# Optimization experiments

Measured on AMD Instinct MI355X. Metric: run time of the kernel, lower is better.

## Reference

```python
import math
import jax, jax.numpy as jnp
from jax import lax

D_MODEL = 2048
BATCH = 1
SEQ = 16384
DEPTH = 4

HEAD_DIM = 128
N_HEADS_A = D_MODEL // HEAD_DIM
N_HEADS_B = D_MODEL // HEAD_DIM
N_KV_GROUPS = 4
HEADS_PER_GROUP = N_HEADS_B // N_KV_GROUPS
D_FF = 4 * D_MODEL
N_A_LAYERS = DEPTH // 2
N_B_LAYERS = DEPTH - N_A_LAYERS
Q_BLOCK = 128
CMP_BLOCK = 32
CMP_STRIDE = 16
CMP_HIDDEN = 256
SEL_BLOCK = 64
N_SELECTED = 16
SEL_RATIO = SEL_BLOCK // CMP_STRIDE
WINDOW = 512
N_BUCKETS = 32
REL_MAX_DIST = 2048
ALPHA = (2.0 * DEPTH) ** 0.25
BETA = (8.0 * DEPTH) ** -0.25
LN_EPS = 1e-5
FORCED_SCORE = 1e4
NEG_BIG = -1e30


def layer_norm(x, g, b):
    xf = x.astype(jnp.float32)
    mu = jnp.mean(xf, axis=-1, keepdims=True)
    var = jnp.mean(jnp.square(xf - mu), axis=-1, keepdims=True)
    y = (xf - mu) * lax.rsqrt(var + LN_EPS)
    return (y * g + b).astype(x.dtype)


def masked_softmax(logits, mask):
    logits = jnp.where(mask, logits, NEG_BIG)
    m = jnp.max(logits, axis=-1, keepdims=True)
    e = jnp.where(mask, jnp.exp(logits - m), 0.0)
    return e / jnp.maximum(jnp.sum(e, axis=-1, keepdims=True), 1e-30)


def rel_bucket(dist):
    n = jnp.maximum(dist, 0)
    exact = N_BUCKETS // 2
    nf = jnp.maximum(n, 1).astype(jnp.float32)
    large = exact + (jnp.log(nf / exact) / math.log(REL_MAX_DIST / exact) * (N_BUCKETS - exact)).astype(jnp.int32)
    large = jnp.minimum(large, N_BUCKETS - 1)
    return jnp.where(n < exact, n, large)


def sq_relu_mlp(x, w1, w2):
    return jnp.square(jax.nn.relu(x @ w1)) @ w2


def fox_attention(x, w_in, b_f, w_o):
    B, S, _ = x.shape
    H, dh = N_HEADS_A, HEAD_DIM
    proj = x @ w_in
    q = proj[..., :H * dh].reshape(B, S, H, dh).transpose(0, 2, 1, 3) * (dh ** -0.5)
    k = proj[..., H * dh:2 * H * dh].reshape(B, S, H, dh).transpose(0, 2, 1, 3)
    v = proj[..., 2 * H * dh:3 * H * dh].reshape(B, S, H, dh).transpose(0, 2, 1, 3)
    log_f = jax.nn.log_sigmoid((proj[..., 3 * H * dh:] + b_f).astype(jnp.float32))
    cum = jnp.cumsum(log_f, axis=1).transpose(0, 2, 1)
    key_pos = jnp.arange(S)

    def block(i):
        t0 = i * Q_BLOCK
        t = t0 + jnp.arange(Q_BLOCK)
        qb = lax.dynamic_slice_in_dim(q, t0, Q_BLOCK, axis=2)
        cb = lax.dynamic_slice_in_dim(cum, t0, Q_BLOCK, axis=2)
        logits = jnp.einsum('bhqd,bhkd->bhqk', qb, k).astype(jnp.float32) + (cb[..., :, None] - cum[..., None, :])
        p = masked_softmax(logits, key_pos[None, :] <= t[:, None])
        o = jnp.einsum('bhqk,bhkd->bqhd', p.astype(v.dtype), v)
        return o.reshape(B, Q_BLOCK, H * dh)

    out = lax.map(block, jnp.arange(S // Q_BLOCK))
    out = out.transpose(1, 0, 2, 3).reshape(B, S, H * dh)
    return out @ w_o


def compress_blocks(kv_raw, pos, w1, w2):
    B, G, S, dh = kv_raw.shape
    chunks = kv_raw.reshape(B, G, S // CMP_STRIDE, CMP_STRIDE, dh)
    blocks = jnp.concatenate([chunks[:, :, :-1], chunks[:, :, 1:]], axis=3) + pos
    flat = blocks.reshape(B, G, blocks.shape[2], CMP_BLOCK * dh)
    return jax.nn.gelu(flat @ w1) @ w2


def shared_kv(h, kv_w, cmp_pos_k, cmp_pos_v, cmp_k_w1, cmp_k_w2, cmp_v_w1, cmp_v_w2):
    B, S, _ = h.shape
    kv = (h @ kv_w).reshape(B, S, 6, N_KV_GROUPS, HEAD_DIM).transpose(2, 0, 3, 1, 4)
    k_cmp = compress_blocks(kv[0], cmp_pos_k, cmp_k_w1, cmp_k_w2)
    v_cmp = compress_blocks(kv[1], cmp_pos_v, cmp_v_w1, cmp_v_w2)
    return k_cmp, v_cmp, kv[2], kv[3], kv[4], kv[5]


def nsa_attention(x, w_in, w_o, rel_bias, k_cmp, v_cmp, k_sel, v_sel, k_win, v_win):
    B, S, _ = x.shape
    H, G, R, dh = N_HEADS_B, N_KV_GROUPS, HEADS_PER_GROUP, HEAD_DIM
    proj = x @ w_in
    q = proj[..., :H * dh].reshape(B, S, G, R, dh).transpose(0, 2, 3, 1, 4) * (dh ** -0.5)
    gates = jax.nn.sigmoid(proj[..., H * dh:].astype(jnp.float32)).reshape(B, S, H, 3).astype(x.dtype)
    n_cmp = k_cmp.shape[2]
    n_sel_blocks = S // SEL_BLOCK
    n_top = min(N_SELECTED, n_sel_blocks)
    table = rel_bias.T.reshape(G, R, N_BUCKETS)
    cmp_end = jnp.arange(n_cmp) * CMP_STRIDE + CMP_BLOCK - 1
    k_win_p = jnp.pad(k_win, ((0, 0), (0, 0), (WINDOW, 0), (0, 0)))
    v_win_p = jnp.pad(v_win, ((0, 0), (0, 0), (WINDOW, 0), (0, 0)))
    b_idx = jnp.arange(B)[:, None, None, None]
    g_idx = jnp.arange(G)[:, None, None, None][None]
    g_idx = g_idx.reshape(1, G, 1, 1)
    gi = jnp.arange(G).reshape(1, G, 1, 1, 1)
    ri = jnp.arange(R).reshape(1, 1, R, 1, 1)
    j_blk = jnp.arange(n_sel_blocks)

    def block(i):
        t0 = i * Q_BLOCK
        t = t0 + jnp.arange(Q_BLOCK)
        qb = lax.dynamic_slice_in_dim(q, t0, Q_BLOCK, axis=3)
        d_c = t[:, None] - cmp_end[None, :]
        lg = jnp.einsum('bgrqd,bgnd->bgrqn', qb, k_cmp).astype(jnp.float32) + table[:, :, rel_bucket(d_c)]
        p_cmp = masked_softmax(lg, d_c >= 0)
        o_cmp = jnp.einsum('bgrqn,bgnd->bgrqd', p_cmp.astype(v_cmp.dtype), v_cmp)
        imp = jnp.pad(jnp.sum(p_cmp, axis=2), ((0, 0), (0, 0), (0, 0), (1, 1)))
        imp_sel = imp[..., :-1].reshape(B, G, Q_BLOCK, n_sel_blocks, SEL_RATIO).sum(-1) + imp[..., SEL_RATIO::SEL_RATIO]
        blk_t = t // SEL_BLOCK
        forced = (j_blk[None, :] == 0) | (j_blk[None, :] == blk_t[:, None]) | (j_blk[None, :] == blk_t[:, None] - 1)
        valid = j_blk[None, :] <= blk_t[:, None]
        score = jnp.where(forced, FORCED_SCORE, jnp.where(valid, imp_sel, -1.0))
        _, top = lax.top_k(score, n_top)
        tok = (top[..., None] * SEL_BLOCK + jnp.arange(SEL_BLOCK)).reshape(B, G, Q_BLOCK, n_top * SEL_BLOCK)
        ks = k_sel[b_idx, g_idx, tok]
        vs = v_sel[b_idx, g_idx, tok]
        d_s = t[:, None] - tok
        lg = jnp.einsum('bgrqd,bgqld->bgrql', qb, ks).astype(jnp.float32) + table[gi, ri, rel_bucket(d_s)[:, :, None]]
        p = masked_softmax(lg, (d_s >= 0)[:, :, None])
        o_sel = jnp.einsum('bgrql,bgqld->bgrqd', p.astype(vs.dtype), vs)
        kw = lax.dynamic_slice_in_dim(k_win_p, t0, WINDOW + Q_BLOCK, axis=2)
        vw = lax.dynamic_slice_in_dim(v_win_p, t0, WINDOW + Q_BLOCK, axis=2)
        s = t0 - WINDOW + jnp.arange(WINDOW + Q_BLOCK)
        d_w = t[:, None] - s[None, :]
        mask_w = (s[None, :] >= 0) & (d_w >= 0) & (d_w < WINDOW)
        lg = jnp.einsum('bgrqd,bgkd->bgrqk', qb, kw).astype(jnp.float32) + table[:, :, rel_bucket(d_w)]
        p = masked_softmax(lg, mask_w)
        o_win = jnp.einsum('bgrqk,bgkd->bgrqd', p.astype(vw.dtype), vw)
        to_bqhd = lambda o: o.transpose(0, 3, 1, 2, 4).reshape(B, Q_BLOCK, H, dh)
        g = lax.dynamic_slice_in_dim(gates, t0, Q_BLOCK, axis=1)
        out = g[..., 0:1] * to_bqhd(o_cmp) + g[..., 1:2] * to_bqhd(o_sel) + g[..., 2:3] * to_bqhd(o_win)
        return out.reshape(B, Q_BLOCK, H * dh)

    out = lax.map(block, jnp.arange(S // Q_BLOCK))
    out = out.transpose(1, 0, 2, 3).reshape(B, S, H * dh)
    return out @ w_o


def setup_inputs(seed: int = 0) -> dict:
    key = jax.random.key(seed)
    ks = jax.random.split(key, 24)
    D, dh, G = D_MODEL, HEAD_DIM, N_KV_GROUPS
    nrm = lambda k, shape, scale: jax.random.normal(k, shape, jnp.float32) * scale
    x = nrm(ks[0], (BATCH, SEQ, D), 1.0)
    fox_w_in = jnp.concatenate([
        nrm(ks[1], (N_A_LAYERS, D, 2 * N_HEADS_A * dh), D ** -0.5),
        nrm(ks[2], (N_A_LAYERS, D, N_HEADS_A * dh), BETA * D ** -0.5),
        nrm(ks[3], (N_A_LAYERS, D, N_HEADS_A), D ** -0.5),
    ], axis=-1)
    fox_b_f = 2.0 + nrm(ks[4], (N_A_LAYERS, N_HEADS_A), 1.0)
    fox_w_o = nrm(ks[5], (N_A_LAYERS, D, D), BETA * D ** -0.5)
    nsa_w_in = nrm(ks[6], (N_B_LAYERS, D, N_HEADS_B * dh + 3 * N_HEADS_B), D ** -0.5)
    nsa_w_o = nrm(ks[7], (N_B_LAYERS, D, D), BETA * D ** -0.5)
    slot_scale = jnp.array([1.0, BETA, 1.0, BETA, 1.0, BETA], jnp.float32)[None, :, None]
    kv_w = (nrm(ks[8], (D, 6, G * dh), D ** -0.5) * slot_scale).reshape(D, 6 * G * dh)
    cmp_pos_k = nrm(ks[9], (CMP_BLOCK, dh), 0.1)
    cmp_pos_v = nrm(ks[10], (CMP_BLOCK, dh), 0.1)
    cmp_k_w1 = nrm(ks[11], (CMP_BLOCK * dh, CMP_HIDDEN), (CMP_BLOCK * dh) ** -0.5)
    cmp_k_w2 = nrm(ks[12], (CMP_HIDDEN, dh), CMP_HIDDEN ** -0.5)
    cmp_v_w1 = nrm(ks[13], (CMP_BLOCK * dh, CMP_HIDDEN), (CMP_BLOCK * dh) ** -0.5)
    cmp_v_w2 = nrm(ks[14], (CMP_HIDDEN, dh), CMP_HIDDEN ** -0.5)
    rel_bias = nrm(ks[15], (N_BUCKETS, N_HEADS_B), 0.5)
    mlp_w1 = nrm(ks[16], (DEPTH, D, D_FF), D ** -0.5)
    mlp_w2 = nrm(ks[17], (DEPTH, D_FF, D), BETA * D_FF ** -0.5)
    ln1_g = 1.0 + nrm(ks[18], (DEPTH, D), 0.02)
    ln1_b = nrm(ks[19], (DEPTH, D), 0.02)
    ln2_g = 1.0 + nrm(ks[20], (DEPTH, D), 0.02)
    ln2_b = nrm(ks[21], (DEPTH, D), 0.02)
    return {"x": x, "fox_w_in": fox_w_in, "fox_b_f": fox_b_f, "fox_w_o": fox_w_o,
            "nsa_w_in": nsa_w_in, "nsa_w_o": nsa_w_o, "kv_w": kv_w,
            "cmp_pos_k": cmp_pos_k, "cmp_pos_v": cmp_pos_v,
            "cmp_k_w1": cmp_k_w1, "cmp_k_w2": cmp_k_w2, "cmp_v_w1": cmp_v_w1, "cmp_v_w2": cmp_v_w2,
            "rel_bias": rel_bias, "mlp_w1": mlp_w1, "mlp_w2": mlp_w2,
            "ln1_g": ln1_g, "ln1_b": ln1_b, "ln2_g": ln2_g, "ln2_b": ln2_b}


def reference(x, fox_w_in, fox_b_f, fox_w_o, nsa_w_in, nsa_w_o, kv_w,
              cmp_pos_k, cmp_pos_v, cmp_k_w1, cmp_k_w2, cmp_v_w1, cmp_v_w2,
              rel_bias, mlp_w1, mlp_w2, ln1_g, ln1_b, ln2_g, ln2_b):
    h = x
    kv = None
    for layer in range(DEPTH):
        if layer < N_A_LAYERS:
            mix = fox_attention(h, fox_w_in[layer], fox_b_f[layer], fox_w_o[layer])
        else:
            b = layer - N_A_LAYERS
            mix = nsa_attention(h, nsa_w_in[b], nsa_w_o[b], rel_bias, *kv)
        h = layer_norm(ALPHA * h + mix, ln1_g[layer], ln1_b[layer])
        h = layer_norm(ALPHA * h + sq_relu_mlp(h, mlp_w1[layer], mlp_w2[layer]), ln2_g[layer], ln2_b[layer])
        if layer == N_A_LAYERS - 1:
            kv = shared_kv(h, kv_w, cmp_pos_k, cmp_pos_v, cmp_k_w1, cmp_k_w2, cmp_v_w1, cmp_v_w2)
    return h
```

## Files before the change

### kernel.hip

```cpp
#include <hip/hip_runtime.h>
#include <hip/hip_cooperative_groups.h>
#include <hip/hip_fp16.h>
#include <cstdio>
#include <cstdint>
namespace cg = cooperative_groups;
namespace pg8 {
#define PG8_LAS __attribute__((address_space(3)))
typedef unsigned short bf16_t;
typedef short bf16x8 __attribute__((ext_vector_type(8)));
typedef float f32x4 __attribute__((ext_vector_type(4)));
typedef unsigned u32x4 __attribute__((ext_vector_type(4)));
constexpr int BM = 256, BK = 64, HALF = 128, HTB = HALF * BK * 2  , STAGE_BYTES = 8 * HTB, NXCD = 8, WGM = 8;

__host__ __device__ __forceinline__ int lds_byte(int r, int c) { const int st = (r >> 4) * 2 + (c >> 5), rr = r & 15, cc = c & 31, ob = rr * 64 + cc * 2; return st * 1024 + (ob ^ (((ob >> 9) & 1) << 5)); }
__host__ __device__ __forceinline__ void stage_rc(int b, int& R, int& C) { const int st = b / 1024, sb = b % 1024, swz = sb ^ (((sb >> 9) & 1) << 5); R = (st >> 1) * 16 + swz / 64; C = (st & 1) * 32 + (swz % 64) / 2; }
__host__ __device__ __forceinline__ int perm32(int rho) { const int n = rho >> 4, i = rho & 15; return 8 * (i >> 2) + 4 * n + (i & 3); }

struct Unit { int pm, pn; };
struct Gemm { const bf16_t* A; const bf16_t* Bt; int M, N, K, lda, ldb; };

struct StaticOrder {
    int nM, nN, nwg, G, c;
    __host__ __device__ void init(int M, int N, int G_, int c_) { nM = M / BM; nN = N / BM; nwg = nM * nN; G = G_; c = c_; }
    __host__ __device__ bool next(int i, Unit& u) const {
// ... 595 lines not shown
                for (int r = 0; r < 16; ++r) { const int d0_ = dq - ((r & 3) + 8 * (r >> 2)), d1_ = d0_ - 32;
                    const unsigned i0 = (unsigned)d0_ < 2047u ? (unsigned)d0_ : 2047u, i1 = (unsigned)d1_ < 2047u ? (unsigned)d1_ : 2047u;
                    const float b0 = a.lut[i0], b1 = a.lut[i1];
                    p0[r] = (unsigned)d0_ < 512u ? p0[r] + b0 : NEG; p1[r] = (unsigned)d1_ < 512u ? p1[r] + b1 : NEG; }
            }
            if (MODE == 1) { (void)online_sm(p0, p1, m, l); }
            else if (MODE == 2) {
                const float mnL = -m * L2E;
#pragma unroll
                for (int r = 0; r < 16; ++r) { p0[r] = __builtin_amdgcn_exp2f(fmaf(p0[r], L2E, mnL)) * inv_l; p1[r] = __builtin_amdgcn_exp2f(fmaf(p1[r], L2E, mnL)) * inv_l; }
                float a0[4], a1[4], x0[4], x1[4];
#pragma unroll
                for (int i = 0; i < 4; ++i) { a0[i] = (p0[4 * i] + p0[4 * i + 1]) + (p0[4 * i + 2] + p0[4 * i + 3]); a1[i] = (p1[4 * i] + p1[4 * i + 1]) + (p1[4 * i + 2] + p1[4 * i + 3]);
                    x0[i] = __shfl_xor(p0[4 * i + 3], 32); x1[i] = __shfl_xor(p1[4 * i + 3], 32); }
                __half* ip = a.imp + 16 * j + hi;
#pragma unroll
                for (int i = 0; i < 4; ++i) { const float e0 = hi ? x0[i] : (i ? x0[i > 0 ? i - 1 : 0] : carry); const float e1 = hi ? x1[i] : (i ? x1[i > 0 ? i - 1 : 0] : x0[3]);
                    ip[2 * i] = __float2half(a0[i] + e0); ip[8 + 2 * i] = __float2half(a1[i] + e1); }
                carry = x1[3];
                bf16x8 pa0, pa1, pa2, pa3; p_to_frags(p0, p1, pa0, pa1, pa2, pa3);
                pv_tile(o, vb0 + buf * SHM_V, pa0, pa1, pa2, pa3);
            } else {
                const float alpha = online_sm(p0, p1, m, l);
                if (__any(alpha < 1.f)) { if (hi == 0) al_l[r32] = alpha; asm volatile("s_waitcnt lgkmcnt(0)" ::: "memory");
#pragma unroll
                    for (int d_ = 0; d_ < 4; ++d_)
#pragma unroll
                        for (int r = 0; r < 16; ++r) o[d_][r] *= al_l[crow(r, hi)]; }
                bf16x8 pa0, pa1, pa2, pa3; p_to_frags(p0, p1, pa0, pa1, pa2, pa3);
                pv_tile(o, vb0 + buf * SHM_V, pa0, pa1, pa2, pa3);
            }
        }
        if (j + 1 < a.j_hi) FL_WRITE(buf ^ 1);
        __syncthreads();
    }
#undef FL_LOAD
#undef FL_WRITE
}

__device__ __forceinline__ void fox_attn_phase(KP p, LAS unsigned char* lds, int layer) {
    const int wid = __builtin_amdgcn_readfirstlane(threadIdx.x >> 6);
    unsigned char* ws = p->ws;
    const bf16_t* Q = (const bf16_t*)(ws + WS_A); const bf16_t* K = Q + (size_t)S_ * DM; const bf16_t* V = K + (size_t)S_ * DM; bf16_t* O = (bf16_t*)(V + (size_t)S_ * DM);
    const float* cumall = (const float*)(ws + WS_CUM);
    const unsigned* nrm = (const unsigned*)(ws + WS_NRM) + layer * 32;
    LAS float* li_l = (LAS float*)(lds + L_WS) + wid * 64;
    LAS int* jl = (LAS int*)(lds + L_CK + 1024);
    for (int I = blockIdx.x; I < 1024; I += gridDim.x) {
        const int kk = I >> 8, qbi = (I >> 4) & 63, h = ((I & 15) + 5 * kk) & 15;
        const int c_ = qbi & 15; const int qb = kk == 0 ? 63 - c_ : (kk == 1 ? c_ : (kk == 2 ? 47 - c_ : 16 + c_));
        {
            int tid_ = threadIdx.x; asm volatile("" : "+v"(tid_));
            const int lane = tid_ & 63, r32 = lane & 31, hi = lane >> 5;
            const int t_w0 = qb * 256 + wid * 32, t_lane = t_w0 + r32;
            const float* cum = cumall + (size_t)h * S_;
            const float B2 = 2.f * sqrtf(__uint_as_float(nrm[h * 2]) * __uint_as_float(nrm[h * 2 + 1])) * 1.01f;
            const float T = cum[qb * 256] + 110.f + B2;
            __syncthreads();
            { const bool ok = (tid_ < qb * 4 + 4) && (cum[64 * (tid_ < 256 ? tid_ : 0) + 63] <= T);
              const unsigned long long bm = __ballot(ok);
              if (lane == 0) jl[wid] = bm ? wid * 64 + (__ffsll((long long)bm) - 1) : (1 << 30); }
            __syncthreads();
            int j_lo = jl[0];
#pragma unroll
            for (int w = 1; w < 8; ++w) j_lo = min(j_lo, jl[w]);
            j_lo = __builtin_amdgcn_readfirstlane(j_lo);
            if (j_lo > qb * 4) j_lo = qb * 4;
            bf16x8 qr[8];
#pragma unroll
            for (int d0 = 0; d0 < 8; ++d0) qr[d0] = *(const bf16x8*)(Q + (size_t)t_lane * DM + h * 128 + d0 * 16 + hi * 8);
            FL a; a.K = K + h * 128; a.V = V + h * 128; a.kstride = DM; a.vstride = DM; a.j_lo = j_lo; a.j_hi = qb * 4 + 4;
            a.cum = cum; a.cq = cum[t_lane]; a.t_lane = t_lane; a.t_w0 = t_w0; a.lut = nullptr; a.imp = nullptr;
            float m = -1e30f, l = 0.f; f32x16 o[4];
#pragma unroll
            for (int d_ = 0; d_ < 4; ++d_)
#pragma unroll
                for (int r = 0; r < 16; ++r) o[d_][r] = 0.f;
            flash_loop<0>(lds, a, qr, m, l, o, 0.f);
            if (hi == 0) li_l[r32] = l; asm volatile("s_waitcnt lgkmcnt(0)" ::: "memory");
            bf16_t* Ow = O + (size_t)t_w0 * DM + h * 128;
            int lo_ = 4 * hi * DM + r32; asm volatile("" : "+v"(lo_));
#pragma unroll
            for (int r = 0; r < 16; ++r) { const int orow = crow(r, hi); const float rli = __builtin_amdgcn_rcpf(li_l[orow]);
#pragma unroll
                for (int d0 = 0; d0 < 4; ++d0) { const float v = o[d0][r] * rli; const float vn = __shfl_xor(v, 1);
                    if ((r32 & 1) == 0) *(unsigned*)(Ow + (lo_ + ((r & 3) + 8 * (r >> 2)) * DM + d0 * 32)) = cvt_pk_bf16(v, vn); } }
        }
    }
}

__device__ __forceinline__ void nsa_attn_phase(KP p, LAS unsigned char* lds) {
    const int tid = threadIdx.x, wid = __builtin_amdgcn_readfirstlane(tid >> 6);
    unsigned char* ws = p->ws;
    const bf16_t* Q = (const bf16_t*)(ws + WS_A); bf16_t* attn = (bf16_t*)(ws + WS_A) + (size_t)S_ * DM; __half* imp = (__half*)(ws + WS_A + 128 * MiB);
    float* partial = (float*)(ws + WS_PRE); const float* gates = (const float*)(ws + WS_GATE);
    const bf16_t* kv = (const bf16_t*)(ws + WS_KV); const bf16_t* kc = (const bf16_t*)(ws + WS_KC); const bf16_t* vc = (const bf16_t*)(ws + WS_VC);
    const bf16_t* vt = (const bf16_t*)(ws + WS_VT); const bf16_t* kfr = (const bf16_t*)(ws + WS_KF); const float* lutg = (const float*)(ws + WS_LUT);
    LAS float* lut = (LAS float*)(lds + L_LUT);
    LAS float* li_l = (LAS float*)(lds + L_WS) + wid * 64;
    const float NEG = -__builtin_inff();
    int g_loaded = -1;
    for (int it = blockIdx.x; it < 1024; it += gridDim.x) {
        const int g = it & 3, tile = 2 * (it >> 3) + ((it >> 2) & 1);
        if (g != g_loaded) {
            __syncthreads();
            for (int i = tid; i < 4 * 2048; i += 512) lut[i] = lutg[g * 4 * 2048 + i];
            __syncthreads();
            g_loaded = g;
        }
        {
            const int t0 = tile * 64;
            {
                const int r = wid & 3, th = wid >> 2, h = g * 4 + r;
                int tid_ = threadIdx.x; asm volatile("" : "+v"(tid_));
                const int lane = tid_ & 63, r32 = lane & 31, hi = lane >> 5;
                const int t_w0 = t0 + 32 * th, t_lane = t_w0 + r32;
                bf16x8 qr[8];
#pragma unroll
                for (int d0 = 0; d0 < 8; ++d0) qr[d0] = *(const bf16x8*)(Q + (size_t)t_lane * DM + h * 128 + d0 * 16 + hi * 8);
                const float g0 = gates[(size_t)t_lane * 48 + h * 3 + 0], g2 = gates[(size_t)t_lane * 48 + h * 3 + 2];
                FL a; a.K = kc + (size_t)g * 1024 * 128; a.V = vc + (size_t)g * 1024 * 128; a.kstride = 128; a.vstride = 128; a.j_lo = 0; a.j_hi = (t0 / 16 + 2) / 64 + 1;
                a.cum = nullptr; a.cq = 0.f; a.t_lane = t_lane; a.t_w0 = t_w0; a.lut = lut + r * 2048; a.imp = imp + ((size_t)h * S_ + t_lane) * 256;
                float m = -1e30f, l = 0.f; f32x16 o[4];
#pragma unroll
                for (int d_ = 0; d_ < 4; ++d_)
#pragma unroll
                    for (int rr = 0; rr < 16; ++rr) o[d_][rr] = 0.f;
                flash_loop<1>(lds, a, qr, m, l, o, 0.f);
                const float inv_l = l > 0.f ? 1.f / l : 0.f;
                flash_loop<2>(lds, a, qr, m, l, o, inv_l);
                float* Pw = partial + (size_t)t_w0 * DM + h * 128;
                int lo_ = 4 * hi * DM + r32; asm volatile("" : "+v"(lo_));
                if (hi == 0) li_l[r32] = g0; asm volatile("s_waitcnt lgkmcnt(0)" ::: "memory");
#pragma unroll
                for (int rr = 0; rr < 16; ++rr) { const int orow = crow(rr, hi); const float f = li_l[orow];
#pragma unroll
                    for (int d0 = 0; d0 < 4; ++d0) Pw[lo_ + ((rr & 3) + 8 * (rr >> 2)) * DM + d0 * 32] = o[d0][rr] * f; }
                a.K = kv + 4 * 512 + g * 128; a.V = kv + 5 * 512 + g * 128; a.kstride = NKV; a.vstride = NKV; a.j_lo = tile >= 8 ? tile - 8 : 0; a.j_hi = tile + 1;
                m = -1e30f; l = 0.f;
#pragma unroll
                for (int d_ = 0; d_ < 4; ++d_)
#pragma unroll
                    for (int rr = 0; rr < 16; ++rr) o[d_][rr] = 0.f;
                flash_loop<3>(lds, a, qr, m, l, o, 0.f);
                asm volatile("s_waitcnt lgkmcnt(0)" ::: "memory");
                int lo2_ = 4 * hi * DM + r32; asm volatile("" : "+v"(lo2_));
                if (hi == 0) li_l[r32] = g2 * (l > 0.f ? 1.f / l : 0.f); asm volatile("s_waitcnt lgkmcnt(0)" ::: "memory");
#pragma unroll
                for (int rr = 0; rr < 16; ++rr) { const int orow = crow(rr, hi); const float f = li_l[orow];
#pragma unroll
                    for (int d0 = 0; d0 < 4; ++d0) { float* pp = Pw + (lo2_ + ((rr & 3) + 8 * (rr >> 2)) * DM + d0 * 32); *pp = *pp + o[d0][rr] * f; } }
            }
            __syncthreads();
            const int nf = tile >= 2 ? 3 : tile + 1;
            {
                int tid_ = threadIdx.x; asm volatile("" : "+v"(tid_));
#pragma nounroll
                for (int s_ = 0; s_ < nf; ++s_) { const int id = s_ == 0 ? 0 : (s_ == nf - 1 ? tile : tile - 1); const int base = s_ == 0 ? 0 : (s_ == 1 ? 32768 : L_END);
                    const u32x4* ks_ = (const u32x4*)(kfr + ((size_t)g * 256 + id) * 8192); const u32x4* vs_ = (const u32x4*)(vt + ((size_t)g * 256 + id) * 8192);
                    u32x4 tk[2], tv[2];
#pragma unroll
                    for (int i = 0; i < 2; ++i) { tk[i] = ks_[tid_ + 512 * i]; tv[i] = vs_[tid_ + 512 * i]; }
#pragma unroll
                    for (int i = 0; i < 2; ++i) { *(LAS u32x4*)(lds + base + (tid_ + 512 * i) * 16) = tk[i]; *(LAS u32x4*)(lds + base + 16384 + (tid_ + 512 * i) * 16) = tv[i]; } }
            }
            __syncthreads();
            {
#pragma nounroll
                for (int tt = 0; tt < 8; ++tt) {
                    int tid_ = threadIdx.x; asm volatile("" : "+v"(tid_));
                    const int lane = tid_ & 63;
                    const int n = lane & 15, kq = lane >> 4, hn = n & 3; const bool hv = n < 4;
                    const LAS float* lutn = lut + hn * 2048;
                    const int t = t0 + 8 * wid + tt; const int blk = tile;
                    float sc[4] = {0.f, 0.f, 0.f, 0.f};
#pragma unroll
                    for (int r = 0; r < 4; ++r) { const u32x2 raw = *(const u32x2*)(imp + ((size_t)(g * 4 + r) * S_ + t) * 256 + lane * 4);
                        sc[0] += __half2float(__ushort_as_half((unsigned short)(raw.x & 0xffffu))); sc[1] += __half2float(__ushort_as_half((unsigned short)(raw.x >> 16)));
                        sc[2] += __half2float(__ushort_as_half((unsigned short)(raw.y & 0xffffu))); sc[3] += __half2float(__ushort_as_half((unsigned short)(raw.y >> 16))); }
#pragma unroll
                    for (int e = 0; e < 4; ++e) { const int j = lane * 4 + e; const bool forced = (j == 0) | (j == blk) | (j == blk - 1);
                        sc[e] = forced ? 1e4f : (j <= blk ? sc[e] : -1.f); }
                    int mysel = -1;
#pragma nounroll
                    for (int k = 0; k < 16; ++k) {
                        float bv = sc[0]; int be = 0;
#pragma unroll
                        for (int e = 1; e < 4; ++e) if (sc[e] > bv) { bv = sc[e]; be = e; }
                        const float wmax = wave_max_fast(bv);
                        if (wmax < 0.f) break;
                        const unsigned long long msk = __ballot(bv == wmax);
                        const int src = __ffsll((long long)msk) - 1;
                        const int jw = __builtin_amdgcn_readlane(lane * 4 + be, src);
                        if (lane == k) mysel = jw;
                        if (lane == src) {
#pragma unroll
                            for (int e = 0; e < 4; ++e) if (be == e) sc[e] = -2.f; }
                    }
                    bf16x8 qb[4];
#pragma unroll
                    for (int ks = 0; ks < 4; ++ks) { qb[ks] = *(const bf16x8*)(Q + (size_t)t * DM + (g * 4 + hn) * 128 + 32 * ks + kq * 8);
                        if (!hv) qb[ks] = (bf16x8){0, 0, 0, 0, 0, 0, 0, 0}; }
                    float m = -1e30f, l = 0.f; f32x4 o[8];
#pragma unroll
                    for (int d_ = 0; d_ < 8; ++d_) o[d_] = (f32x4){0.f, 0.f, 0.f, 0.f};
                    const int nsel = __builtin_popcountll(__ballot(mysel >= 0));
                    bf16x8 kf[16], vf[16];
                    const bf16_t* Kg = kfr + (size_t)g * 256 * 8192 + lane * 8;
                    const bf16_t* Vg = vt + (size_t)g * 256 * 8192 + lane * 8;
#define SEL_QK() f32x4 s[4]; _Pragma("unroll") for (int sub = 0; sub < 4; ++sub) { s[sub] = (f32x4){0.f, 0.f, 0.f, 0.f}; \
                            _Pragma("unroll") for (int ks = 0; ks < 4; ++ks) s[sub] = __builtin_amdgcn_mfma_f32_16x16x32_bf16(kf[sub * 4 + ks], qb[ks], s[sub], 0, 0, 0); }
#define SEL_SM_PV(sb_) { const int dq = t - (sb_) * 64 - 4 * kq; float pmax = NEG; \
                        _Pragma("unroll") for (int sub = 0; sub < 4; ++sub) _Pragma("unroll") for (int i = 0; i < 4; ++i) { const int d = dq - 16 * sub - i; const unsigned idx = (unsigned)d < 2047u ? (unsigned)d : 2047u; \
                                const float v = d >= 0 ? s[sub][i] + lutn[idx] : NEG; s[sub][i] = v; pmax = fmaxf(pmax, v); } \
                        if (!__all(pmax <= m + 8.f)) {     \
                            pmax = fmaxf(pmax, __shfl_xor(pmax, 16)); pmax = fmaxf(pmax, __shfl_xor(pmax, 32)); \
                            const float mn = fmaxf(m, pmax); const float alpha = __builtin_amdgcn_exp2f((m - mn) * L2E); m = mn; l *= alpha; \
                            _Pragma("unroll") for (int d_ = 0; d_ < 8; ++d_) o[d_] = o[d_] * alpha; } \
                        const float mnL = -m * L2E; float ps = 0.f; \
                        _Pragma("unroll") for (int sub = 0; sub < 4; ++sub) _Pragma("unroll") for (int i = 0; i < 4; ++i) { s[sub][i] = __builtin_amdgcn_exp2f(fmaf(s[sub][i], L2E, mnL)); ps += s[sub][i]; } \
                        l += ps; \
                        bf16x8 pb[2]; { const u32x4 w0 = pack8bf(s[0], s[1]), w1 = pack8bf(s[2], s[3]); pb[0] = *reinterpret_cast<const bf16x8*>(&w0); pb[1] = *reinterpret_cast<const bf16x8*>(&w1); } \
                        SBAR(); \
                        _Pragma("unroll") for (int d_ = 0; d_ < 8; ++d_) _Pragma("unroll") for (int s2 = 0; s2 < 2; ++s2) o[d_] = __builtin_amdgcn_mfma_f32_16x16x32_bf16(vf[d_ * 2 + s2], pb[s2], o[d_], 0, 0, 0); }
#pragma nounroll
                    for (int b = 0; b < nf; ++b) {
                        const int sb = b == 0 ? 0 : (b == nf - 1 ? tile : tile - 1);
                        const LAS unsigned char* fb = lds + (b == 0 ? 0 : (b == 1 ? 32768 : L_END)) + lane * 16;
#pragma unroll
                        for (int f = 0; f < 16; ++f) { kf[f] = *(const LAS bf16x8*)(fb + f * 1024); vf[f] = *(const LAS bf16x8*)(fb + 16384 + f * 1024); }
                        SEL_QK();
                        SEL_SM_PV(sb);
                    }
                    if (nsel > nf) {
                    int sb = __builtin_amdgcn_readfirstlane(__shfl(mysel, nf));
                    { const bf16_t* Kp = Kg + (size_t)sb * 8192;
#pragma unroll
                      for (int f = 0; f < 16; ++f) kf[f] = *(const bf16x8*)(Kp + f * 512); }
#pragma nounroll
                    for (int b = nf; b < nsel; ++b) {
                        const int sbn = __builtin_amdgcn_readfirstlane(__shfl(mysel, b + 1 < nsel ? b + 1 : b));
                        { const bf16_t* Vp = Vg + (size_t)sb * 8192;
#pragma unroll
                          for (int f = 0; f < 16; ++f) vf[f] = *(const bf16x8*)(Vp + f * 512); }
                        SBAR();
                        SEL_QK();
                        SBAR();
                        { const bf16_t* Kp = Kg + (size_t)sbn * 8192;
#pragma unroll
                          for (int f = 0; f < 16; ++f) kf[f] = *(const bf16x8*)(Kp + f * 512); }
                        SBAR();
                        SEL_SM_PV(sb);
                        sb = sbn;
                    }
                    }
#undef SEL_QK
#undef SEL_SM_PV
                    l += __shfl_xor(l, 16); l += __shfl_xor(l, 32);
                    const float g1 = gates[(size_t)t * 48 + (g * 4 + hn) * 3 + 1];
                    const float f = g1 * (l > 0.f ? 1.f / l : 0.f);
                    if (hv) {
#pragma unroll
                        for (int d_ = 0; d_ < 8; ++d_) { const size_t off = (size_t)t * DM + (g * 4 + n) * 128 + 16 * d_ + 4 * kq;
                            const f32x4 pp = *(const f32x4*)(partial + off); const f32x4 r4 = pp + o[d_] * f;
                            u32x2 w; w.x = cvt_pk_bf16(r4[0], r4[1]); w.y = cvt_pk_bf16(r4[2], r4[3]); *(u32x2*)(attn + off) = w; }
                    }
                }
            }
        }
    }
}

#define XB_TMO      128
#define XB_XCNT(j)  (256  + 64 * (j))
#define XB_XSUB(j)  (1280 + 64 * (j))
#define XB_XGEN(j)  (2304 + 64 * (j))
#define XB_TOP      3328
#define XB_TOPGEN   3392
#define XCD_BAR_WORDS 3456
#define XB_SPIN_CAP (1u << 18)
__device__ __forceinline__ unsigned xb_ld(unsigned* p)              { return __hip_atomic_load(p, __ATOMIC_RELAXED, __HIP_MEMORY_SCOPE_AGENT); }
__device__ __forceinline__ unsigned xb_add(unsigned* p, unsigned v) { return __hip_atomic_fetch_add(p, v, __ATOMIC_RELAXED, __HIP_MEMORY_SCOPE_AGENT); }
__device__ __forceinline__ unsigned xb_xcc_id() { return (unsigned)__builtin_amdgcn_s_getreg((3 << 11) | 20) & 0xFu; }
#define XB_SPIN(cond, bar) do { unsigned _sp = 0; while (cond) { __builtin_amdgcn_s_sleep(1); \
    if ((++_sp & 255u) == 0u) { if (xb_ld(&(bar)[XB_TMO])) break; if (_sp > XB_SPIN_CAP) { atomicAdd(&(bar)[XB_TMO], 1u); break; } } } } while (0)

struct XcdBarrier {
    unsigned* bar; unsigned x;
    volatile LAS unsigned* st;
};

__device__ __forceinline__ XcdBarrier xcd_barrier_post(unsigned* bar, volatile LAS unsigned* st) {
    XcdBarrier b; b.bar = bar; b.x = xb_xcc_id(); b.st = st;
    if (threadIdx.x == 0) (void)xb_add(&bar[XB_XCNT(b.x)], 1u);
    return b;
}
__device__ __forceinline__ void xcd_barrier_complete(unsigned* bar, unsigned x, unsigned& nloc, unsigned& nx) {
    const unsigned G = gridDim.x * gridDim.y * gridDim.z;
    unsigned sum, cnt, mine, sp = 0u;
    for (;;) {
        sum = 0u; cnt = 0u; mine = 0u;
#pragma unroll
        for (unsigned j = 0; j < 16; ++j) { const unsigned c = xb_ld(&bar[XB_XCNT(j)]); sum += c; cnt += (c > 0u) ? 1u : 0u; mine = (j == x) ? c : mine; }
        if (sum == G) break;
        __builtin_amdgcn_s_sleep(1);
        if ((++sp & 255u) == 0u) { if (xb_ld(&bar[XB_TMO])) break; if (sp > XB_SPIN_CAP) { atomicAdd(&bar[XB_TMO], 1u); break; } }
    }
    nloc = mine > 0u ? mine : 1u; nx = cnt > 0u ? cnt : 1u;
}

__device__ __forceinline__ void xcd_barrier(const XcdBarrier& b) {
    asm volatile("s_waitcnt vmcnt(0)" ::: "memory");
    __syncthreads();
    if (threadIdx.x == 0) {
        unsigned* bar = b.bar;
        __builtin_amdgcn_s_waitcnt(0);
        unsigned nloc = b.st[0], nx = b.st[1];
        if (nloc == 0u) { xcd_barrier_complete(bar, b.x, nloc, nx); b.st[0] = nloc; b.st[1] = nx; }
        const unsigned old = xb_add(&bar[XB_XSUB(b.x)], 1u);
        const unsigned gen = old / nloc;
        if (old + 1u == (gen + 1u) * nloc) {
            __builtin_amdgcn_fence(__ATOMIC_RELEASE, "agent");
            asm volatile("s_waitcnt vmcnt(0)" ::: "memory");
            const unsigned og = xb_add(&bar[XB_TOP], 1u);
            const unsigned tg = og / nx;
            if (og + 1u == (tg + 1u) * nx) xb_add(&bar[XB_TOPGEN], 1u);
            else XB_SPIN(xb_ld(&bar[XB_TOPGEN]) == tg, bar);
            __builtin_amdgcn_fence(__ATOMIC_ACQUIRE, "agent");
            xb_add(&bar[XB_XGEN(b.x)], 1u);
            asm volatile("s_waitcnt vmcnt(0)" ::: "memory");
        } else {
            XB_SPIN(xb_ld(&bar[XB_XGEN(b.x)]) == gen, bar);
            __builtin_amdgcn_fence(__ATOMIC_ACQUIRE, "agent");
            asm volatile("s_waitcnt vmcnt(0)" ::: "memory");
        }
    }
    __syncthreads();
}


#define RUN_GEMM2(EpiT, epi, Aptr, Btptr, Mv, Nv, Kv, ldav, ldbv, cidx) do { const pg8::Gemm g_{(Aptr), (Btptr), (Mv), (Nv), (Kv), (ldav), (ldbv)}; pg8::StaticOrder so_; so_.init((Mv), (Nv), (int)gridDim.x, (cidx)); \
        pg8::gemm_phase<EpiT, pg8::StaticOrder, true, true>(lds, g_, so_, (epi)); } while (0)
#define RUN_GEMM(EpiT, epi, Aptr, Btptr, Mv, Nv, Kv, ldav, cidx) RUN_GEMM2(EpiT, epi, Aptr, Btptr, Mv, Nv, Kv, ldav, Kv, cidx)

__global__ void __launch_bounds__(512, 2) mega_fwd(Params p_unused) {
    extern __shared__ __attribute__((aligned(16))) unsigned char lds_raw[];
    LAS unsigned char* lds = (LAS unsigned char*)lds_raw;
    cg::grid_group grid = cg::this_grid();
    const size_t SD = (size_t)S_ * DM;
#define WSP(off) (KARGS()->ws + (off))
    LAS unsigned* bst = (LAS unsigned*)(lds + LDS_BYTES - 16);
    if (threadIdx.x < 4) bst[threadIdx.x] = 0u;
    __syncthreads();
    (void)xcd_barrier_post((unsigned*)(KARGS()->ws + WS_BAR), (volatile LAS unsigned*)bst);
#define GSYNC() do { XcdBarrier b_; b_.bar = (unsigned*)(KARGS()->ws + WS_BAR); b_.x = xb_xcc_id(); b_.st = (volatile LAS unsigned*)bst; xcd_barrier(b_); } while (0)
    prologue(KARGS(), lds);
    grid.sync();
#pragma nounroll
    for (int L = 0; L < 4; ++L) {
        const int bid = (int)blockIdx.x, G = (int)gridDim.x;
        if (L < 2) {
            { KP p = KARGS(); unsigned char* ws = p->ws; bf16_t* A0 = (bf16_t*)(ws + WS_A);
              EpiFoxQKV E{A0, (float*)(ws + WS_FLOG), p->in[I_FOXBF] + L * 16};
              RUN_GEMM(EpiFoxQKV, E, (const bf16_t*)(ws + WS_HBF), (const bf16_t*)(ws + WS_WFOXIN) + (size_t)L * NFOX * DM, S_, NFOX, DM, DM, bid); }
            GSYNC();
            scan_phase(KARGS(), lds, L == 0, L);
            GSYNC();
            fox_attn_phase(KARGS(), lds, L);
            GSYNC();
        } else {
            if (L == 2) {
                { KP p = KARGS(); unsigned char* ws = p->ws;
                  EpiKV E{(bf16_t*)(ws + WS_KV), (bf16_t*)(ws + WS_RAWK), (bf16_t*)(ws + WS_RAWV), (bf16_t*)(ws + WS_VT), (bf16_t*)(ws + WS_KF)};
                  RUN_GEMM(EpiKV, E, (const bf16_t*)(ws + WS_HBF), (const bf16_t*)(ws + WS_WKV), S_, NKV, DM, DM, bid); }
                GSYNC();
#pragma nounroll
                for (int idx = 0; idx < 16; ++idx) { KP p = KARGS(); unsigned char* ws = p->ws; const int mat = idx >> 3, ch = idx & 7;
                    EpiPart E{(float*)(ws + WS_CPART) + (size_t)idx * 4096 * 256};
                    RUN_GEMM2(EpiPart, E, (const bf16_t*)(ws + (mat ? WS_RAWV : WS_RAWK)) + ch * 512, (const bf16_t*)(ws + WS_WC1) + (size_t)mat * 256 * 4096 + ch * 512, 4096, 256, 512, 2048, 4096, (bid + G - 16 * idx) % G);
                }
                GSYNC();
                cmp2_phase(KARGS(), lds);
                GSYNC();
            }
            { KP p = KARGS(); unsigned char* ws = p->ws;
              EpiNsaQ E{(bf16_t*)(ws + WS_A), (float*)(ws + WS_GATE)};
              RUN_GEMM(EpiNsaQ, E, (const bf16_t*)(ws + WS_HBF), (const bf16_t*)(ws + WS_WNSAIN) + (size_t)(L - 2) * NNSA * DM, S_, NNSA, DM, DM, bid); }
            GSYNC();
            nsa_attn_phase(KARGS(), lds);
            GSYNC();
        }
        { KP p = KARGS(); unsigned char* ws = p->ws; bf16_t* A0 = (bf16_t*)(ws + WS_A);
          const float* hres = L == 0 ? p->in[I_X] : p->out;
          const bf16_t* attn = L < 2 ? A0 + 3 * SD : A0 + SD;
          const bf16_t* wo = L < 2 ? (const bf16_t*)(ws + WS_WFOXO) + (size_t)L * DM * DM : (const bf16_t*)(ws + WS_WNSAO) + (size_t)(L - 2) * DM * DM;
          EpiRes E{hres, (float*)(ws + WS_PRE)}; RUN_GEMM(EpiRes, E, attn, wo, S_, DM, DM, DM, bid); }
        GSYNC();
        { KP p = KARGS(); ln_phase((const float*)(p->ws + WS_PRE), p->in[I_LN1G] + L * DM, p->in[I_LN1B] + L * DM, p->out, (bf16_t*)(p->ws + WS_HBF)); }
        GSYNC();
        { KP p = KARGS(); unsigned char* ws = p->ws;
          EpiRelu2 E{(bf16_t*)(ws + WS_A)}; RUN_GEMM(EpiRelu2, E, (const bf16_t*)(ws + WS_HBF), (const bf16_t*)(ws + WS_W1) + (size_t)L * FF * DM, S_, FF, DM, DM, bid); }
        GSYNC();
        { KP p = KARGS(); unsigned char* ws = p->ws;
          EpiRes E{p->out, (float*)(ws + WS_PRE)}; RUN_GEMM(EpiRes, E, (const bf16_t*)(ws + WS_A), (const bf16_t*)(ws + WS_W2) + (size_t)L * DM * FF, S_, DM, FF, FF, bid); }
        GSYNC();
        { KP p = KARGS(); ln_phase((const float*)(p->ws + WS_PRE), p->in[I_LN2G] + L * DM, p->in[I_LN2B] + L * DM, p->out, (bf16_t*)(p->ws + WS_HBF)); }
        GSYNC();
    }
}

extern "C" void kernel_launch(void* const* d_in, const int* in_sizes, int n_in, void* d_out, int out_size, void* d_ws, size_t ws_size, hipStream_t stream) {
    static int grid = 0;
    if (grid == 0) {
        if (n_in != 20 || out_size != S_ * DM || ws_size < WS_END) { fprintf(stderr, "kernel_launch: unexpected shapes (n_in %d out %d ws %zu)\n", n_in, out_size, ws_size); grid = -1; return; }
        int dev = 0, cus = 0, per_cu = 0;
        (void)hipGetDevice(&dev); (void)hipDeviceGetAttribute(&cus, hipDeviceAttributeMultiprocessorCount, dev);
        if (hipFuncSetAttribute((const void*)mega_fwd, hipFuncAttributeMaxDynamicSharedMemorySize, LDS_BYTES) != hipSuccess) fprintf(stderr, "kernel_launch: hipFuncSetAttribute failed\n");
        if (hipOccupancyMaxActiveBlocksPerMultiprocessor(&per_cu, (const void*)mega_fwd, 512, LDS_BYTES) != hipSuccess || per_cu < 1) per_cu = 1;
        (void)hipGetLastError();
        if (cus <= 0) cus = 256;
        grid = cus * per_cu;
    }
    if (grid < 0) return;
    Params p{};
// ... 8 lines not shown
```

Before: 11.15 ms.

## Batch four query tokens per MFMA column in selected-block attention using union block lists

The selected-block attention is restructured so each wave first computes top-k selections for its eight tokens into LDS, then processes four tokens at once. Each token occupies four head columns of the 16-wide MFMA instead of one token with twelve zero-padded columns. For each group of four tokens, a union bitmap of selected blocks is built with LDS atomics and compacted into a block list. K/V for each block in the list is loaded once and shared, with per-token masking of blocks that token did not select. The LDS staging of the forced blocks (0, tile-1, tile) is removed, and those blocks now stream from global memory like the rest. This replaces padded MFMA work and duplicated K/V loads, at the cost of iterating the union of selected blocks, which can be up to four times the per-token count.

```diff
diff --git a/kernel.hip b/kernel.hip
--- a/kernel.hip
+++ b/kernel.hip
@@ -771,124 +771,129 @@
                     for (int d0 = 0; d0 < 4; ++d0) { float* pp = Pw + (lo2_ + ((rr & 3) + 8 * (rr >> 2)) * DM + d0 * 32); *pp = *pp + o[d0][rr] * f; } }
             }
             __syncthreads();
-            const int nf = tile >= 2 ? 3 : tile + 1;
-            {
+            LAS int* selbuf = (LAS int*)(lds + L_END);
+            LAS unsigned* bmw = (LAS unsigned*)(lds + L_END + 4096) + wid * 8;
+            LAS unsigned char* listw = (LAS unsigned char*)(lds + L_END + 4096 + 256) + wid * 256;
+#pragma nounroll
+            for (int tt = 0; tt < 8; ++tt) {
                 int tid_ = threadIdx.x; asm volatile("" : "+v"(tid_));
+                const int lane = tid_ & 63;
+                const int t = t0 + 8 * wid + tt; const int blk = tile;
+                float sc[4] = {0.f, 0.f, 0.f, 0.f};
+#pragma unroll
+                for (int r = 0; r < 4; ++r) { const u32x2 raw = *(const u32x2*)(imp + ((size_t)(g * 4 + r) * S_ + t) * 256 + lane * 4);
+                    sc[0] += __half2float(__ushort_as_half((unsigned short)(raw.x & 0xffffu))); sc[1] += __half2float(__ushort_as_half((unsigned short)(raw.x >> 16)));
+                    sc[2] += __half2float(__ushort_as_half((unsigned short)(raw.y & 0xffffu))); sc[3] += __half2float(__ushort_as_half((unsigned short)(raw.y >> 16))); }
+#pragma unroll
+                for (int e = 0; e < 4; ++e) { const int j = lane * 4 + e; const bool forced = (j == 0) | (j == blk) | (j == blk - 1);
+                    sc[e] = forced ? 1e4f : (j <= blk ? sc[e] : -1.f); }
+                int mysel = -1;
 #pragma nounroll
-                for (int s_ = 0; s_ < nf; ++s_) { const int id = s_ == 0 ? 0 : (s_ == nf - 1 ? tile : tile - 1); const int base = s_ == 0 ? 0 : (s_ == 1 ? 32768 : L_END);
-                    const u32x4* ks_ = (const u32x4*)(kfr + ((size_t)g * 256 + id) * 8192); const u32x4* vs_ = (const u32x4*)(vt + ((size_t)g * 256 + id) * 8192);
-                    u32x4 tk[2], tv[2];
-#pragma unroll
-                    for (int i = 0; i < 2; ++i) { tk[i] = ks_[tid_ + 512 * i]; tv[i] = vs_[tid_ + 512 * i]; }
-#pragma unroll
-                    for (int i = 0; i < 2; ++i) { *(LAS u32x4*)(lds + base + (tid_ + 512 * i) * 16) = tk[i]; *(LAS u32x4*)(lds + base + 16384 + (tid_ + 512 * i) * 16) = tv[i]; } }
+                for (int k = 0; k < 16; ++k) {
+                    float bv = sc[0]; int be = 0;
+#pragma unroll
+                    for (int e = 1; e < 4; ++e) if (sc[e] > bv) { bv = sc[e]; be = e; }
+                    const float wmax = wave_max_fast(bv);
+                    if (wmax < 0.f) break;
+                    const unsigned long long msk = __ballot(bv == wmax);
+                    const int src = __ffsll((long long)msk) - 1;
+                    const int jw = __builtin_amdgcn_readlane(lane * 4 + be, src);
+                    if (lane == k) mysel = jw;
+                    if (lane == src) {
+#pragma unroll
+                        for (int e = 0; e < 4; ++e) if (be == e) sc[e] = -2.f; }
+                }
+                if (lane < 16) selbuf[(8 * wid + tt) * 16 + lane] = mysel;
             }
-            __syncthreads();
-            {
+            asm volatile("s_waitcnt lgkmcnt(0)" ::: "memory");
 #pragma nounroll
-                for (int tt = 0; tt < 8; ++tt) {
-                    int tid_ = threadIdx.x; asm volatile("" : "+v"(tid_));
-                    const int lane = tid_ & 63;
-                    const int n = lane & 15, kq = lane >> 4, hn = n & 3; const bool hv = n < 4;
-                    const LAS float* lutn = lut + hn * 2048;
-                    const int t = t0 + 8 * wid + tt; const int blk = tile;
-                    float sc[4] = {0.f, 0.f, 0.f, 0.f};
-#pragma unroll
-                    for (int r = 0; r < 4; ++r) { const u32x2 raw = *(const u32x2*)(imp + ((size_t)(g * 4 + r) * S_ + t) * 256 + lane * 4);
-                        sc[0] += __half2float(__ushort_as_half((unsigned short)(raw.x & 0xffffu))); sc[1] += __half2float(__ushort_as_half((unsigned short)(raw.x >> 16)));
-                        sc[2] += __half2float(__ushort_as_half((unsigned short)(raw.y & 0xffffu))); sc[3] += __half2float(__ushort_as_half((unsigned short)(raw.y >> 16))); }
-#pragma unroll
-                    for (int e = 0; e < 4; ++e) { const int j = lane * 4 + e; const bool forced = (j == 0) | (j == blk) | (j == blk - 1);
-                        sc[e] = forced ? 1e4f : (j <= blk ? sc[e] : -1.f); }
-                    int mysel = -1;
+            for (int cgi = 0; cgi < 2; ++cgi) {
+                int tid_ = threadIdx.x; asm volatile("" : "+v"(tid_));
+                const int lane = tid_ & 63, n = lane & 15, kq = lane >> 4, hn = n & 3, tq = n >> 2;
+                const LAS float* lutn = lut + hn * 2048;
+                const int pk = selbuf[(8 * wid + cgi * 4 + (lane >> 4)) * 16 + (lane & 15)];
+                if (lane < 8) bmw[lane] = 0u;
+                asm volatile("s_waitcnt lgkmcnt(0)" ::: "memory");
+                if (pk >= 0) atomicOr((unsigned*)(bmw + (pk >> 5)), 1u << (pk & 31));
+                asm volatile("s_waitcnt vmcnt(0) lgkmcnt(0)" ::: "memory");
+                int nl = 0;
+#pragma unroll
+                for (int c = 0; c < 4; ++c) { const unsigned long long mc = (unsigned long long)bmw[2 * c] | ((unsigned long long)bmw[2 * c + 1] << 32);
+                    if ((mc >> lane) & 1ull) listw[nl + __builtin_popcountll(mc & ((1ull << lane) - 1ull))] = (unsigned char)(64 * c + lane);
+                    nl += __builtin_popcountll(mc); }
+                nl = __builtin_amdgcn_readfirstlane(nl);
+                asm volatile("s_waitcnt lgkmcnt(0)" ::: "memory");
+                const int tcol = t0 + 8 * wid + cgi * 4 + tq;
+                bf16x8 qb[4];
+#pragma unroll
+                for (int ks = 0; ks < 4; ++ks) qb[ks] = *(const bf16x8*)(Q + (size_t)tcol * DM + (g * 4 + hn) * 128 + 32 * ks + kq * 8);
+                const float g1 = gates[(size_t)tcol * 48 + (g * 4 + hn) * 3 + 1];
+                float m = -1e30f, l = 0.f; f32x4 o[8];
+#pragma unroll
+                for (int d_ = 0; d_ < 8; ++d_) o[d_] = (f32x4){0.f, 0.f, 0.f, 0.f};
+                bf16x8 kf[16], vf[16];
+                const bf16_t* Kg = kfr + (size_t)g * 256 * 8192 + lane * 8;
+                const bf16_t* Vg = vt + (size_t)g * 256 * 8192 + lane * 8;
+                int sb = __builtin_amdgcn_readfirstlane((int)listw[0]);
+                { const bf16_t* Kp = Kg + (size_t)sb * 8192;
+#pragma unroll
+                  for (int f = 0; f < 16; ++f) kf[f] = *(const bf16x8*)(Kp + f * 512); }
 #pragma nounroll
-                    for (int k = 0; k < 16; ++k) {
-                        float bv = sc[0]; int be = 0;
-#pragma unroll
-                        for (int e = 1; e < 4; ++e) if (sc[e] > bv) { bv = sc[e]; be = e; }
-                        const float wmax = wave_max_fast(bv);
-                        if (wmax < 0.f) break;
-                        const unsigned long long msk = __ballot(bv == wmax);
-                        const int src = __ffsll((long long)msk) - 1;
-                        const int jw = __builtin_amdgcn_readlane(lane * 4 + be, src);
-                        if (lane == k) mysel = jw;
-                        if (lane == src) {
-#pragma unroll
-                            for (int e = 0; e < 4; ++e) if (be == e) sc[e] = -2.f; }
-                    }
-                    bf16x8 qb[4];
-#pragma unroll
-                    for (int ks = 0; ks < 4; ++ks) { qb[ks] = *(const bf16x8*)(Q + (size_t)t * DM + (g * 4 + hn) * 128 + 32 * ks + kq * 8);
-                        if (!hv) qb[ks] = (bf16x8){0, 0, 0, 0, 0, 0, 0, 0}; }
-                    float m = -1e30f, l = 0.f; f32x4 o[8];
-#pragma unroll
-                    for (int d_ = 0; d_ < 8; ++d_) o[d_] = (f32x4){0.f, 0.f, 0.f, 0.f};
-                    const int nsel = __builtin_popcountll(__ballot(mysel >= 0));
-                    bf16x8 kf[16], vf[16];
-                    const bf16_t* Kg = kfr + (size_t)g * 256 * 8192 + lane * 8;
-                    const bf16_t* Vg = vt + (size_t)g * 256 * 8192 + lane * 8;
-#define SEL_QK() f32x4 s[4]; _Pragma("unroll") for (int sub = 0; sub < 4; ++sub) { s[sub] = (f32x4){0.f, 0.f, 0.f, 0.f}; \
-                            _Pragma("unroll") for (int ks = 0; ks < 4; ++ks) s[sub] = __builtin_amdgcn_mfma_f32_16x16x32_bf16(kf[sub * 4 + ks], qb[ks], s[sub], 0, 0, 0); }
-#define SEL_SM_PV(sb_) { const int dq = t - (sb_) * 64 - 4 * kq; float pmax = NEG; \
-                        _Pragma("unroll") for (int sub = 0; sub < 4; ++sub) _Pragma("unroll") for (int i = 0; i < 4; ++i) { const int d = dq - 16 * sub - i; const unsigned idx = (unsigned)d < 2047u ? (unsigned)d : 2047u; \
-                                const float v = d >= 0 ? s[sub][i] + lutn[idx] : NEG; s[sub][i] = v; pmax = fmaxf(pmax, v); } \
-                        if (!__all(pmax <= m + 8.f)) {     \
-                            pmax = fmaxf(pmax, __shfl_xor(pmax, 16)); pmax = fmaxf(pmax, __shfl_xor(pmax, 32)); \
-                            const float mn = fmaxf(m, pmax); const float alpha = __builtin_amdgcn_exp2f((m - mn) * L2E); m = mn; l *= alpha; \
-                            _Pragma("unroll") for (int d_ = 0; d_ < 8; ++d_) o[d_] = o[d_] * alpha; } \
-                        const float mnL = -m * L2E; float ps = 0.f; \
-                        _Pragma("unroll") for (int sub = 0; sub < 4; ++sub) _Pragma("unroll") for (int i = 0; i < 4; ++i) { s[sub][i] = __builtin_amdgcn_exp2f(fmaf(s[sub][i], L2E, mnL)); ps += s[sub][i]; } \
-                        l += ps; \
-                        bf16x8 pb[2]; { const u32x4 w0 = pack8bf(s[0], s[1]), w1 = pack8bf(s[2], s[3]); pb[0] = *reinterpret_cast<const bf16x8*>(&w0); pb[1] = *reinterpret_cast<const bf16x8*>(&w1); } \
-                        SBAR(); \
-                        _Pragma("unroll") for (int d_ = 0; d_ < 8; ++d_) _Pragma("unroll") for (int s2 = 0; s2 < 2; ++s2) o[d_] = __builtin_amdgcn_mfma_f32_16x16x32_bf16(vf[d_ * 2 + s2], pb[s2], o[d_], 0, 0, 0); }
-#pragma nounroll
-                    for (int b = 0; b < nf; ++b) {
-                        const int sb = b == 0 ? 0 : (b == nf - 1 ? tile : tile - 1);
-                        const LAS unsigned char* fb = lds + (b == 0 ? 0 : (b == 1 ? 32768 : L_END)) + lane * 16;
-#pragma unroll
-                        for (int f = 0; f < 16; ++f) { kf[f] = *(const LAS bf16x8*)(fb + f * 1024); vf[f] = *(const LAS bf16x8*)(fb + 16384 + f * 1024); }
-                        SEL_QK();
-                        SEL_SM_PV(sb);
-                    }
-                    if (nsel > nf) {
-                    int sb = __builtin_amdgcn_readfirstlane(__shfl(mysel, nf));
-                    { const bf16_t* Kp = Kg + (size_t)sb * 8192;
+                for (int b = 0; b < nl; ++b) {
+                    const int sbn = __builtin_amdgcn_readfirstlane((int)listw[b + 1 < nl ? b + 1 : b]);
+                    { const bf16_t* Vp = Vg + (size_t)sb * 8192;
+#pragma unroll
+                      for (int f = 0; f < 16; ++f) vf[f] = *(const bf16x8*)(Vp + f * 512); }
+                    const unsigned long long bal = __ballot(pk == sb);
+                    const bool colpick = ((bal >> (16 * tq)) & 0xFFFFull) != 0ull;
+                    SBAR();
+                    f32x4 s[4];
+#pragma unroll
+                    for (int sub = 0; sub < 4; ++sub) { s[sub] = (f32x4){0.f, 0.f, 0.f, 0.f};
+#pragma unroll
+                        for (int ks = 0; ks < 4; ++ks) s[sub] = __builtin_amdgcn_mfma_f32_16x16x32_bf16(kf[sub * 4 + ks], qb[ks], s[sub], 0, 0, 0); }
+                    SBAR();
+                    { const bf16_t* Kp = Kg + (size_t)sbn * 8192;
 #pragma unroll
                       for (int f = 0; f < 16; ++f) kf[f] = *(const bf16x8*)(Kp + f * 512); }
-#pragma nounroll
-                    for (int b = nf; b < nsel; ++b) {
-                        const int sbn = __builtin_amdgcn_readfirstlane(__shfl(mysel, b + 1 < nsel ? b + 1 : b));
-                        { const bf16_t* Vp = Vg + (size_t)sb * 8192;
-#pragma unroll
-                          for (int f = 0; f < 16; ++f) vf[f] = *(const bf16x8*)(Vp + f * 512); }
-                        SBAR();
-                        SEL_QK();
-                        SBAR();
-                        { const bf16_t* Kp = Kg + (size_t)sbn * 8192;
-#pragma unroll
-                          for (int f = 0; f < 16; ++f) kf[f] = *(const bf16x8*)(Kp + f * 512); }
-                        SBAR();
-                        SEL_SM_PV(sb);
-                        sb = sbn;
-                    }
-                    }
-#undef SEL_QK
-#undef SEL_SM_PV
-                    l += __shfl_xor(l, 16); l += __shfl_xor(l, 32);
-                    const float g1 = gates[(size_t)t * 48 + (g * 4 + hn) * 3 + 1];
-                    const float f = g1 * (l > 0.f ? 1.f / l : 0.f);
-                    if (hv) {
-#pragma unroll
-                        for (int d_ = 0; d_ < 8; ++d_) { const size_t off = (size_t)t * DM + (g * 4 + n) * 128 + 16 * d_ + 4 * kq;
-                            const f32x4 pp = *(const f32x4*)(partial + off); const f32x4 r4 = pp + o[d_] * f;
-                            u32x2 w; w.x = cvt_pk_bf16(r4[0], r4[1]); w.y = cvt_pk_bf16(r4[2], r4[3]); *(u32x2*)(attn + off) = w; }
-                    }
+                    SBAR();
+                    const int dq = tcol - sb * 64 - 4 * kq; float pmax = NEG;
+#pragma unroll
+                    for (int sub = 0; sub < 4; ++sub)
+#pragma unroll
+                        for (int i = 0; i < 4; ++i) { const int d = dq - 16 * sub - i; const unsigned idx = (unsigned)d < 2047u ? (unsigned)d : 2047u;
+                            const float v = (colpick && d >= 0) ? s[sub][i] + lutn[idx] : NEG; s[sub][i] = v; pmax = fmaxf(pmax, v); }
+                    if (!__all(pmax <= m + 8.f)) {
+                        pmax = fmaxf(pmax, __shfl_xor(pmax, 16)); pmax = fmaxf(pmax, __shfl_xor(pmax, 32));
+                        const float mn = fmaxf(m, pmax); const float alpha = __builtin_amdgcn_exp2f((m - mn) * L2E); m = mn; l *= alpha;
+#pragma unroll
+                        for (int d_ = 0; d_ < 8; ++d_) o[d_] = o[d_] * alpha; }
+                    const float mnL = -m * L2E; float ps = 0.f;
+#pragma unroll
+                    for (int sub = 0; sub < 4; ++sub)
+#pragma unroll
+                        for (int i = 0; i < 4; ++i) { s[sub][i] = __builtin_amdgcn_exp2f(fmaf(s[sub][i], L2E, mnL)); ps += s[sub][i]; }
+                    l += ps;
+                    bf16x8 pb[2];
+                    { const u32x4 w0 = pack8bf(s[0], s[1]), w1 = pack8bf(s[2], s[3]); pb[0] = *reinterpret_cast<const bf16x8*>(&w0); pb[1] = *reinterpret_cast<const bf16x8*>(&w1); }
+                    SBAR();
+#pragma unroll
+                    for (int d_ = 0; d_ < 8; ++d_)
+#pragma unroll
+                        for (int s2 = 0; s2 < 2; ++s2) o[d_] = __builtin_amdgcn_mfma_f32_16x16x32_bf16(vf[d_ * 2 + s2], pb[s2], o[d_], 0, 0, 0);
+                    sb = sbn;
                 }
+                l += __shfl_xor(l, 16); l += __shfl_xor(l, 32);
+                const float f = g1 * (l > 0.f ? 1.f / l : 0.f);
+#pragma unroll
+                for (int d_ = 0; d_ < 8; ++d_) { const size_t off = (size_t)tcol * DM + (g * 4 + hn) * 128 + 16 * d_ + 4 * kq;
+                    const f32x4 pp = *(const f32x4*)(partial + off); const f32x4 r4 = pp + o[d_] * f;
+                    u32x2 w; w.x = cvt_pk_bf16(r4[0], r4[1]); w.y = cvt_pk_bf16(r4[2], r4[3]); *(u32x2*)(attn + off) = w; }
             }
         }
     }
 }
+
 
 #define XB_TMO      128
 #define XB_XCNT(j)  (256  + 64 * (j))
```

Measured after the change: 10.16 ms. 1.1x faster.
